# Performance work log

Hardware: AMD Instinct MI355X
Metric: run time of the kernel (lower is better)

## Reference

```python
"""Hybrid decoder trunk (Hymba-style parallel head groups).

Each of DEPTH layers: pre-RMSNorm -> ONE combined input projection whose columns are
partitioned between two head groups that read the same normalised input:
  group A: sliding-window (128) grouped-query attention with learned per-head sinks
           (gpt-oss style) and full-head-dim rotary (theta 1e4), computed in banded blocks;
  group B: multi-head latent attention (DeepSeek-V3 style) with low-rank q / kv compression,
           RMSNorm on the latents and a decoupled shared rotary key, causal over all
           positions, swept in 128-query blocks.
Group outputs are RMS-normalised per group (learned gains), concatenated, and mapped by ONE
output projection; plain residual add; then pre-RMSNorm SwiGLU FFN with residual add.
16 learned meta tokens are prepended before layer 0 and dropped at the end; final RMSNorm.

Inputs: x (BATCH, SEQ, D_MODEL) float32 plus stacked per-layer parameters.
Output: (BATCH, SEQ, D_MODEL).
"""
import jax, jax.numpy as jnp
from jax import lax

D_MODEL = 1024
BATCH = 8
SEQ = 4096
DEPTH = 4

N_META = 16
BLOCK = 128
WINDOW = 128
ROPE_THETA = 10000.0
EPS = 1e-6
NEG = -1e30
SWA_HEADS = 8
SWA_KV_HEADS = 2
SWA_HEAD_DIM = 64
SWA_GROUP = SWA_HEADS // SWA_KV_HEADS
MLA_HEADS = 8
MLA_Q_RANK = 256
MLA_KV_RANK = 128
MLA_NOPE_DIM = 64
MLA_ROPE_DIM = 32
MLA_V_DIM = 64
MLA_QK_DIM = MLA_NOPE_DIM + MLA_ROPE_DIM
SWA_Q_W = SWA_HEADS * SWA_HEAD_DIM
SWA_KV_W = SWA_KV_HEADS * SWA_HEAD_DIM
MLA_OUT_W = MLA_HEADS * MLA_V_DIM
MIX_W = SWA_Q_W + MLA_OUT_W
IN_W = SWA_Q_W + 2 * SWA_KV_W + MLA_Q_RANK + MLA_KV_RANK + MLA_ROPE_DIM
D_FF = -(-8 * D_MODEL // (3 * 256)) * 256


def rmsnorm(x, g):
    xf = x.astype(jnp.float32)
    y = xf * lax.rsqrt(jnp.mean(xf * xf, axis=-1, keepdims=True) + EPS)
    return (y * g.astype(jnp.float32)).astype(x.dtype)


def rope(x, pos):
    d = x.shape[-1]
    inv = ROPE_THETA ** (-jnp.arange(0, d, 2, dtype=jnp.float32) / d)
    ang = pos[:, None] * inv[None, :]
    cos = jnp.cos(ang)[:, None, :]
    sin = jnp.sin(ang)[:, None, :]
    xf = x.astype(jnp.float32)
    x1, x2 = xf[..., : d // 2], xf[..., d // 2:]
    return jnp.concatenate([x1 * cos - x2 * sin, x2 * cos + x1 * sin], -1).astype(x.dtype)


def swa_sink_attention(q, k, v, sinks, key_valid):
    B, T, _, D = q.shape
    nb = T // BLOCK
    qb = q.reshape(B, nb, BLOCK, SWA_KV_HEADS, SWA_GROUP, D)
    kb = k.reshape(B, nb, BLOCK, SWA_KV_HEADS, D)
    vb = v.reshape(B, nb, BLOCK, SWA_KV_HEADS, D)
    prev = lambda a: jnp.concatenate([jnp.zeros_like(a[:, :1]), a[:, :-1]], axis=1)
    kw = jnp.concatenate([prev(kb), kb], axis=2)
    vw = jnp.concatenate([prev(vb), vb], axis=2)
    s = jnp.einsum("bnqhgd,bnkhd->bhgnqk", qb, kw,
                   preferred_element_type=jnp.float32) * (D ** -0.5)
    qpos = jnp.arange(T).reshape(nb, BLOCK)
    kpos = jnp.concatenate([qpos - BLOCK, qpos], axis=1)
    kv_ok = key_valid.reshape(nb, BLOCK)
    kv_ok = jnp.concatenate(
        [jnp.concatenate([jnp.zeros((1, BLOCK), bool), kv_ok[:-1]], 0), kv_ok], 1)
    diff = qpos[:, :, None] - kpos[:, None, :]
    mask = (diff >= 0) & (diff < WINDOW) & kv_ok[:, None, :]
    s = jnp.where(mask, s, NEG)
    sink = jnp.broadcast_to(
        sinks.astype(jnp.float32).reshape(SWA_KV_HEADS, SWA_GROUP)[None, :, :, None, None, None],
        s.shape[:-1] + (1,))
    p = jax.nn.softmax(jnp.concatenate([s, sink], axis=-1), axis=-1)[..., :-1]
    o = jnp.einsum("bhgnqk,bnkhd->bnqhgd", p.astype(v.dtype), vw)
    return o.reshape(B, T, SWA_HEADS * D)


def causal_block_attention(q, k, v, key_valid):
    B, T, H, dqk = q.shape
    nb = T // BLOCK
    scale = dqk ** -0.5
    qb = jnp.moveaxis(q.reshape(B, nb, BLOCK, H, dqk), 1, 0)
    kpos = jnp.arange(T)

    def one_block(args):
        qblk, i = args
        s = jnp.einsum("bqhd,bkhd->bhqk", qblk, k,
                       preferred_element_type=jnp.float32) * scale
        qpos = i * BLOCK + jnp.arange(BLOCK)
        mask = (kpos[None, :] <= qpos[:, None]) & key_valid[None, :]
        p = jax.nn.softmax(jnp.where(mask, s, NEG), axis=-1)
        return jnp.einsum("bhqk,bkhd->bqhd", p.astype(v.dtype), v)

    o = lax.map(one_block, (qb, jnp.arange(nb)))
    return jnp.moveaxis(o, 0, 1).reshape(B, T, H * v.shape[-1])


def setup_inputs(seed: int = 0) -> dict:
    key = jax.random.key(seed)
    ks = jax.random.split(key, 20)
    f32 = jnp.float32
    nrm = lambda k, shape, scale: jax.random.normal(k, shape, f32) * scale
    gain = lambda k, shape: 1.0 + 0.02 * jax.random.normal(k, shape, f32)
    return {
        "x": nrm(ks[0], (BATCH, SEQ, D_MODEL), 1.0),
        "meta_tokens": nrm(ks[1], (N_META, D_MODEL), 1.0),
        "attn_norm": gain(ks[2], (DEPTH, D_MODEL)),
        "w_in": nrm(ks[3], (DEPTH, D_MODEL, IN_W), D_MODEL ** -0.5),
        "q_norm": gain(ks[4], (DEPTH, MLA_Q_RANK)),
        "w_q_up": nrm(ks[5], (DEPTH, MLA_Q_RANK, MLA_HEADS * MLA_QK_DIM), MLA_Q_RANK ** -0.5),
        "kv_norm": gain(ks[6], (DEPTH, MLA_KV_RANK)),
        "w_kv_up": nrm(ks[7], (DEPTH, MLA_KV_RANK, MLA_HEADS * (MLA_NOPE_DIM + MLA_V_DIM)),
                        MLA_KV_RANK ** -0.5),
        "sinks": nrm(ks[8], (DEPTH, SWA_HEADS), 1.0),
        "out_norm_swa": gain(ks[9], (DEPTH, SWA_Q_W)),
        "out_norm_mla": gain(ks[10], (DEPTH, MLA_OUT_W)),
        "w_o": nrm(ks[11], (DEPTH, MIX_W, D_MODEL), MIX_W ** -0.5),
        "ffn_norm": gain(ks[12], (DEPTH, D_MODEL)),
        "w_gate": nrm(ks[13], (DEPTH, D_MODEL, D_FF), D_MODEL ** -0.5),
        "w_up": nrm(ks[14], (DEPTH, D_MODEL, D_FF), D_MODEL ** -0.5),
        "w_down": nrm(ks[15], (DEPTH, D_FF, D_MODEL), D_FF ** -0.5),
        "final_norm": gain(ks[16], (D_MODEL,)),
    }


def reference(x, meta_tokens, attn_norm, w_in, q_norm, w_q_up, kv_norm, w_kv_up, sinks,
              out_norm_swa, out_norm_mla, w_o, ffn_norm, w_gate, w_up, w_down, final_norm):
    B, S, D = x.shape
    front = (-N_META) % BLOCK
    back = (-S) % BLOCK
    T = front + N_META + S + back
    h = jnp.concatenate([
        jnp.zeros((B, front, D), x.dtype),
        jnp.broadcast_to(meta_tokens.astype(x.dtype)[None], (B, N_META, D)),
        x,
        jnp.zeros((B, back, D), x.dtype)], axis=1)
    idx = jnp.arange(T)
    key_valid = (idx >= front) & (idx < front + N_META + S)
    pos = (idx - front).astype(jnp.float32)

    o1 = SWA_Q_W
    o2 = o1 + SWA_KV_W
    o3 = o2 + SWA_KV_W
    o4 = o3 + MLA_Q_RANK
    o5 = o4 + MLA_KV_RANK
    for l in range(DEPTH):
        u = rmsnorm(h, attn_norm[l])
        proj = u @ w_in[l]
        q_a = rope(proj[..., :o1].reshape(B, T, SWA_HEADS, SWA_HEAD_DIM), pos)
        k_a = rope(proj[..., o1:o2].reshape(B, T, SWA_KV_HEADS, SWA_HEAD_DIM), pos)
        v_a = proj[..., o2:o3].reshape(B, T, SWA_KV_HEADS, SWA_HEAD_DIM)
        out_a = swa_sink_attention(q_a, k_a, v_a, sinks[l], key_valid)
        q_b = (rmsnorm(proj[..., o3:o4], q_norm[l]) @ w_q_up[l]).reshape(
            B, T, MLA_HEADS, MLA_QK_DIM)
        kv_b = (rmsnorm(proj[..., o4:o5], kv_norm[l]) @ w_kv_up[l]).reshape(
            B, T, MLA_HEADS, MLA_NOPE_DIM + MLA_V_DIM)
        k_rope = rope(proj[..., o5:][:, :, None, :], pos)
        q_full = jnp.concatenate(
            [q_b[..., :MLA_NOPE_DIM], rope(q_b[..., MLA_NOPE_DIM:], pos)], axis=-1)
        k_full = jnp.concatenate(
            [kv_b[..., :MLA_NOPE_DIM],
             jnp.broadcast_to(k_rope, (B, T, MLA_HEADS, MLA_ROPE_DIM))], axis=-1)
        v_b = kv_b[..., MLA_NOPE_DIM:]
        out_b = causal_block_attention(q_full, k_full, v_b, key_valid)
        mix = jnp.concatenate([rmsnorm(out_a, out_norm_swa[l]),
                               rmsnorm(out_b, out_norm_mla[l])], axis=-1)
        h = h + mix @ w_o[l]
        u = rmsnorm(h, ffn_norm[l])
        h = h + (jax.nn.silu(u @ w_gate[l]) * (u @ w_up[l])) @ w_down[l]

    h = rmsnorm(h, final_norm)
    start = front + N_META
    return h[:, start:start + S]
```

## Files before the change

### kernel.hip

```cpp
#include <hip/hip_runtime.h>
#include <hip/hip_cooperative_groups.h>
#include <cstdio>
#include <cstdint>
namespace cg = cooperative_groups;

constexpr int BATCH = 8, SEQ = 4096, DM = 1024, DEPTH = 4, NMETA = 16, FRONT = 112, TT = 4224;
constexpr int MROWS = BATCH * TT;
constexpr int INW = 1184, INP = 1280, DFF = 2816, GUP = 2 * DFF;
constexpr float RMS_EPS = 1e-6f;
constexpr float LOG2E = 1.4426950408889634f;
constexpr float LOG2_THETA = 13.287712379549449f;
constexpr float INV_2PI = 0.15915494309189535f;

namespace pg8 {
#define PG8_LAS __attribute__((address_space(3)))
typedef unsigned short bf16_t;
typedef short bf16x8 __attribute__((ext_vector_type(8)));
typedef float f32x4 __attribute__((ext_vector_type(4)));
typedef unsigned u32x4 __attribute__((ext_vector_type(4)));
constexpr int BM = 256, BK = 64, HALF = 128, HTB = HALF * BK * 2  , STAGE_BYTES = 8 * HTB, NXCD = 8, WGM = 8;

__host__ __device__ __forceinline__ int lds_byte(int r, int c) { const int st = (r >> 4) * 2 + (c >> 5), rr = r & 15, cc = c & 31, ob = rr * 64 + cc * 2; return st * 1024 + (ob ^ (((ob >> 9) & 1) << 5)); }
__host__ __device__ __forceinline__ void stage_rc(int b, int& R, int& C) { const int st = b / 1024, sb = b % 1024, swz = sb ^ (((sb >> 9) & 1) << 5); R = (st >> 1) * 16 + swz / 64; C = (st & 1) * 32 + (swz % 64) / 2; }
__host__ __device__ __forceinline__ int perm32(int rho) { const int n = rho >> 4, i = rho & 15; return 8 * (i >> 2) + 4 * n + (i & 3); }
// ... 70 lines not shown
                    const float sn = __builtin_amdgcn_sinf(rev), cs = __builtin_amdgcn_cosf(rev); o1[e] = x1[e] * cs - x2[e] * sn; o2[e] = x2[e] * cs + x1[e] * sn; }
#pragma unroll
                for (int b = 0; b < EPI_NB; ++b) { const size_t pr = EPI_PROW(row, b); bf16_t* d; int half;
                    if (pn < 2) { d = qa + pr * 512 + (4 * pn + wc) * 64 + 16 * n + 4 * fq; half = 32; }
                    else if (!is_kr) { d = ka + pr * 128 + wc * 64 + 16 * n + 4 * fq; half = 32; }
                    else { d = kr + pr * 32 + 4 * fq; half = 16; }
                    st_bf16x4(d, o1); st_bf16x4(d + half, o2); }
            }
        } else if (pn == 3) {
            float ss = 0.f;
#pragma unroll
            for (int n = 0; n < 2; ++n) { const int c = 32 * wc + 16 * n + 4 * fq; const f32x4 v = a[0][n] * rs, w = a[1][n] * rs;
#pragma unroll
                for (int b = 0; b < EPI_NB; ++b) st_bf16x4(va + EPI_PROW(row, b) * 128 + c, v);
                st_bf16x4(kvlat + (size_t)row * 128 + c, w); ss += sq4(w); }
            ss += __shfl_xor(ss, 16); ss += __shfl_xor(ss, 32);
            if (fq == 0) ssq_kv[(size_t)row * 4 + wc] = ss;
        } else {
            float ss = 0.f;
#pragma unroll
            for (int bj = 0; bj < 2; ++bj)
#pragma unroll
                for (int n = 0; n < 2; ++n) { const int c = 128 * bj + 32 * wc + 16 * n + 4 * fq; const f32x4 v = a[bj][n] * rs; st_bf16x4(qlat + (size_t)row * 256 + c, v); ss += sq4(v); }
            ss += __shfl_xor(ss, 16); ss += __shfl_xor(ss, 32);
            if (fq == 0) ssq_q[(size_t)row * 4 + wc] = ss;
        }
    }
    __device__ __forceinline__ void operator()(const f32x4 (&acc)[2][2][4][2], const Unit& u, int wr, int wc, int fr, int fq) const { EPI_MAIN_LOOP(row_epi(a_, row, u.pn, wc, fr, fq)) }
};

template <bool META> struct EpiQup {
    static constexpr bool PERM = false, AFTER_DRAIN = false, MIDSCALE = false;
    const float* ssq_q; bf16_t* qm;
    __device__ __forceinline__ void mid(f32x4 (&)[2][2][4][2], const Unit&, int, int, int, int) const {}
    __device__ __forceinline__ void row_epi(const f32x4 (&a)[2][2], int row, int pn, int wc, int fr, int fq) const {
        const float rs = rsq(sum4(ssq_q, row) * (1.0f / 256.0f) + RMS_EPS);
        if (pn < 2) {
#pragma unroll
            for (int bj = 0; bj < 2; ++bj)
#pragma unroll
                for (int n = 0; n < 2; ++n) { const int head = 4 * pn + 2 * bj + (wc >> 1), d = 32 * (wc & 1) + 16 * n + 4 * fq; const f32x4 v = a[bj][n] * rs;
#pragma unroll
                    for (int b = 0; b < EPI_NB; ++b) st_bf16x4(qm + EPI_PROW(row, b) * 768 + head * 96 + d, v); }
        } else {
            const float pos = META ? (float)row : (float)((row & 4095) + NMETA);
#pragma unroll
            for (int n = 0; n < 2; ++n) { const int head = 2 * wc + n; const f32x4 x1 = a[0][n] * rs, x2 = a[1][n] * rs; f32x4 o1, o2;
#pragma unroll
                for (int e = 0; e < 4; ++e) { const float inv = __builtin_amdgcn_exp2f(-(float)(4 * fq + e) * (LOG2_THETA / 16.0f)); const float ang = pos * inv; float rev = ang * INV_2PI; rev = rev - floorf(rev);
                    const float sn = __builtin_amdgcn_sinf(rev), cs = __builtin_amdgcn_cosf(rev); o1[e] = x1[e] * cs - x2[e] * sn; o2[e] = x2[e] * cs + x1[e] * sn; }
#pragma unroll
                for (int b = 0; b < EPI_NB; ++b) { bf16_t* qrow = qm + EPI_PROW(row, b) * 768; st_bf16x4(qrow + head * 96 + 64 + 4 * fq, o1); st_bf16x4(qrow + head * 96 + 80 + 4 * fq, o2); } }
        }
    }
    __device__ __forceinline__ void operator()(const f32x4 (&acc)[2][2][4][2], const Unit& u, int wr, int wc, int fr, int fq) const { EPI_MAIN_LOOP(row_epi(a_, row, u.pn, wc, fr, fq)) }
};

template <bool META> struct EpiKvup {
    static constexpr bool PERM = false, AFTER_DRAIN = false, MIDSCALE = false;
    const float* ssq_kv; bf16_t *kn, *vb;
    __device__ __forceinline__ void mid(f32x4 (&)[2][2][4][2], const Unit&, int, int, int, int) const {}
    __device__ __forceinline__ void row_epi(const f32x4 (&a)[2][2], int row, int pn, int wc, int fr, int fq) const {
        bf16_t* dst = (pn < 2 ? kn : vb) + (pn & 1) * 256;
        const float rs = rsq(sum4(ssq_kv, row) * (1.0f / 128.0f) + RMS_EPS);
#pragma unroll
        for (int bj = 0; bj < 2; ++bj)
#pragma unroll
            for (int n = 0; n < 2; ++n) { const f32x4 v = a[bj][n] * rs;
#pragma unroll
                for (int b = 0; b < EPI_NB; ++b) st_bf16x4(dst + EPI_PROW(row, b) * 512 + 128 * bj + 32 * wc + 16 * n + 4 * fq, v); }
    }
    __device__ __forceinline__ void operator()(const f32x4 (&acc)[2][2][4][2], const Unit& u, int wr, int wc, int fr, int fq) const { EPI_MAIN_LOOP(row_epi(a_, row, u.pn, wc, fr, fq)) }
};

struct EpiResid {
    static constexpr bool PERM = false, AFTER_DRAIN = false;
    float* H; bf16_t* HB; float* hss_out; const float* ssq_o;
    __device__ __forceinline__ void resid_row(const f32x4 (&a)[2][2], int row, float rs, int pn, int wc, int fr, int fq) const {
        float ss = 0.f;
#pragma unroll
        for (int bj = 0; bj < 2; ++bj)
#pragma unroll
            for (int n = 0; n < 2; ++n) { const size_t off = (size_t)row * DM + pn * BM + 128 * bj + 32 * wc + 16 * n + 4 * fq;
                const f32x4 hv = *(const f32x4*)(H + off) + a[bj][n] * rs; *(f32x4*)(H + off) = hv; st_bf16x4(HB + off, hv); ss += sq4(hv); }
        ss += __shfl_xor(ss, 16); ss += __shfl_xor(ss, 32);
        if (fq == 0) hss_out[(size_t)row * 16 + 4 * pn + wc] = ss;
    }
    __device__ __forceinline__ void two_scales(size_t prow, float& f, float& rb) const {
        const f32x4* p = (const f32x4*)(ssq_o + prow * 16); const f32x4 a = p[0], b = p[1], c = p[2], d = p[3];
        const float sa = ((a.x + a.y) + (a.z + a.w)) + ((b.x + b.y) + (b.z + b.w)), sb = ((c.x + c.y) + (c.z + c.w)) + ((d.x + d.y) + (d.z + d.w));
        const float va = sa * (1.0f / 512.0f) + RMS_EPS, vb = sb * (1.0f / 512.0f) + RMS_EPS; f = sqrtf(vb / va); rb = rsq(vb);
    }
};
template <bool META> struct EpiOut : EpiResid {
    static constexpr bool MIDSCALE = true;
    PG8_LAS unsigned char* xlds;
    __device__ __forceinline__ void prep(const Unit& u, int wid, int wr, int lane) const {
        PG8_LAS float* tab = (PG8_LAS float*)(xlds + wid * 1024);
#pragma unroll
        for (int j = 0; j < 2; ++j) { const int idx = lane + 64 * j; const int row = u.pm * BM + (idx >> 6) * HALF + wr * 64 + (idx & 63);
            float f, rb; two_scales((size_t)prow_of(row), f, rb); tab[2 * idx] = f; tab[2 * idx + 1] = rb; }
    }
    __device__ __forceinline__ void mid(f32x4 (&acc)[2][2][4][2], const Unit& u, int wr, int wc, int fr, int fq) const {
        const int wid = wr * 4 + wc; const PG8_LAS float* tab = (const PG8_LAS float*)(xlds + wid * 1024);
#pragma unroll
        for (int ai = 0; ai < 2; ++ai)
#pragma unroll
            for (int m = 0; m < 4; ++m) {
                const float f = tab[2 * (ai * 64 + m * 16 + fr)];
#pragma unroll
                for (int bj = 0; bj < 2; ++bj)
#pragma unroll
                    for (int n = 0; n < 2; ++n) acc[ai][bj][m][n] *= f;
            }
    }
    __device__ __forceinline__ void operator()(const f32x4 (&acc)[2][2][4][2], const Unit& u, int wr, int wc, int fr, int fq) const {
        const PG8_LAS float* tab = (const PG8_LAS float*)(xlds + (wr * 4 + wc) * 1024);
        EPI_MAIN_LOOP(resid_row(a_, row, tab[2 * (ai * 64 + m * 16 + fr) + 1], u.pn, wc, fr, fq))
    }
    __device__ __forceinline__ void mid_row(f32x4 (&a)[2][2], int row) const { float f, rb; two_scales((size_t)(FRONT + row), f, rb);
#pragma unroll
        for (int bj = 0; bj < 2; ++bj)
#pragma unroll
            for (int n = 0; n < 2; ++n) a[bj][n] *= f; }
    __device__ __forceinline__ void row_epi(const f32x4 (&a)[2][2], int row, int pn, int wc, int fr, int fq) const { float f, rb; two_scales((size_t)(FRONT + row), f, rb); resid_row(a, row, rb, pn, wc, fr, fq); }
};
template <bool META> struct EpiDown : EpiResid {
    static constexpr bool MIDSCALE = false;
    __device__ __forceinline__ void mid(f32x4 (&)[2][2][4][2], const Unit&, int, int, int, int) const {}
    __device__ __forceinline__ void row_epi(const f32x4 (&a)[2][2], int row, int pn, int wc, int fr, int fq) const { resid_row(a, row, 1.0f, pn, wc, fr, fq); }
    __device__ __forceinline__ void operator()(const f32x4 (&acc)[2][2][4][2], const Unit& u, int wr, int wc, int fr, int fq) const { EPI_MAIN_LOOP(resid_row(a_, row, 1.0f, u.pn, wc, fr, fq)) }
};

template <bool META> struct EpiGU {
    static constexpr bool PERM = false, AFTER_DRAIN = false, MIDSCALE = false;
    const float* hss; bf16_t* act;
    __device__ __forceinline__ void mid(f32x4 (&)[2][2][4][2], const Unit&, int, int, int, int) const {}
    __device__ __forceinline__ void row_epi(const f32x4 (&a)[2][2], int row, int pn, int wc, int fr, int fq) const {
        const float rs = rsq(sum16(hss, row) * (1.0f / DM) + RMS_EPS);
#pragma unroll
        for (int n = 0; n < 2; ++n) { const f32x4 g = a[0][n] * rs, up = a[1][n] * rs; f32x4 o;
#pragma unroll
            for (int e = 0; e < 4; ++e) o[e] = g[e] * up[e] * __builtin_amdgcn_rcpf(1.0f + __builtin_amdgcn_exp2f(-g[e] * LOG2E));
            st_bf16x4(act + (size_t)row * DFF + 128 * pn + 32 * wc + 16 * n + 4 * fq, o); }
    }
    __device__ __forceinline__ void operator()(const f32x4 (&acc)[2][2][4][2], const Unit& u, int wr, int wc, int fr, int fq) const { EPI_MAIN_LOOP(row_epi(a_, row, u.pn, wc, fr, fq)) }
};

template <class Epi>
__device__ __forceinline__ void skinny_phase(PG8_LAS unsigned char* lds, const bf16_t* A16, const bf16_t* Bt, int K, int NN, const Epi& E) {
    int tid_ = threadIdx.x; asm volatile("" : "+v"(tid_));
    const int tid = tid_, lane = tid & 63, wid = __builtin_amdgcn_readfirstlane(tid >> 6), fr = lane & 15, fq = lane >> 4;
    const int nk = K / 32;
    for (int task = blockIdx.x; task < 4 * NN; task += gridDim.x) {
        const int pn = task >> 2, wc = task & 3;
        f32x4 a[2][2];
#pragma unroll
        for (int bj = 0; bj < 2; ++bj)
#pragma unroll
            for (int n = 0; n < 2; ++n) a[bj][n] = (f32x4){0.f, 0.f, 0.f, 0.f};
        bool scaled = false;
        for (int it = wid; it < nk; it += 8) {
            const int k0 = 32 * it;
            if constexpr (Epi::MIDSCALE) { if (!scaled && k0 >= (K >> 1)) { E.mid_row(a, fr); scaled = true; } }
            const bf16x8 av = *(const bf16x8*)(A16 + (size_t)fr * K + k0 + 8 * fq);
#pragma unroll
            for (int bj = 0; bj < 2; ++bj)
// ... 277 lines not shown
constexpr size_t WS_R = WS_PART + 8 * MiB;
constexpr size_t R_QA = 0, R_KA = R_QA + (size_t)MROWS * 512 * 2, R_VA = R_KA + (size_t)MROWS * 128 * 2, R_QLAT = R_VA + (size_t)MROWS * 128 * 2, R_KVLAT = R_QLAT + (size_t)MROWS * 256 * 2,
                 R_KR = R_KVLAT + (size_t)MROWS * 128 * 2, R_QM = R_KR + (size_t)MROWS * 32 * 2, R_KN = R_QM + (size_t)MROWS * 768 * 2, R_VB = R_KN + (size_t)MROWS * 512 * 2,
                 R_O = R_VB + (size_t)MROWS * 512 * 2, R_END = R_O + (size_t)MROWS * 1024 * 2;
constexpr size_t R_ACT = 0;
static_assert((size_t)MROWS * DFF * 2 <= R_END, "act overlay");
constexpr size_t WS_END = WS_R + R_END;
static_assert(WS_END <= 512 * MiB, "workspace must fit 512 MiB");

struct Args {
    const float *x, *meta, *attn_norm, *w_in, *q_norm, *w_q_up, *kv_norm, *w_kv_up, *sinks, *out_norm_swa, *out_norm_mla, *w_o, *ffn_norm, *w_gate, *w_up, *w_down, *final_norm;
    float* out; unsigned char* ws; int ph_lo, ph_hi;
};

__device__ __forceinline__ unsigned f2bf_u(float f) { unsigned u = __builtin_bit_cast(unsigned, f); return (u + 0x7fffu + ((u >> 16) & 1u)) >> 16; }
__device__ __forceinline__ unsigned pk2(float lo, float hi) { return f2bf_u(lo) | (f2bf_u(hi) << 16); }
__device__ __forceinline__ float wave_sum(float v) {
#pragma unroll
    for (int o = 1; o < 64; o <<= 1) v += __shfl_xor(v, o);
    return v;
}

__device__ __forceinline__ int src_in(int np) { const int pn = np >> 8, bj = (np >> 7) & 1, o = np & 127;
    if (pn < 2) return (4 * pn + (o >> 5)) * 64 + (o & 31) + 32 * bj;
    if (pn == 2) { if (o < 64) return 512 + (o >> 5) * 64 + (o & 31) + 32 * bj; if (o < 80) return 1152 + (o - 64) + 16 * bj; return -1; }
    if (pn == 3) return bj ? 1024 + o : 640 + o;
    return 768 + 128 * bj + o; }
__device__ __forceinline__ int src_qup(int np) { const int pn = np >> 8, op = np & 255;
    if (pn < 2) return (4 * pn + (op >> 6)) * 96 + (op & 63);
    const int bj = op >> 7, o = op & 127; return (o >> 4) * 96 + 64 + (o & 15) + 16 * bj; }
__device__ __forceinline__ int src_kvup(int np) { const int pn = np >> 8, op = np & 255; return (4 * (pn & 1) + (op >> 6)) * 128 + (pn >= 2 ? 64 : 0) + (op & 63); }

template <int MODE>
__device__ __forceinline__ void conv_item(const float* W, const float* W2, const float* gain, const float* gain2, int K, int Nsrc, bf16* WT, LAS float* scr, int item, int nblk, int lane) {
    const int kb = item / nblk, nb = item % nblk, k0 = 64 * kb, n0 = 32 * nb;
    const int np = n0 + (lane & 31);
    int src; float cs = 1.0f; const float* Wp = W;
    if (MODE == 0) { src = src_in(np); if (np < 512) cs = 0.125f * LOG2E; }
    else if (MODE == 1) { src = src_qup(np); cs = 0.10206207261596577f * LOG2E; }
    else if (MODE == 2) src = src_kvup(np);
    else if (MODE == 4) { src = 128 * (np >> 8) + (np & 127); if ((np >> 7) & 1) Wp = W2; }
    else src = np;
#pragma unroll 8
    for (int i = 0; i < 32; ++i) { const int kk = 2 * i + (lane >> 5), k = k0 + kk;
        float g = 1.0f; if (MODE == 3) g = (k < 512) ? gain[k] : gain2[k - 512]; else if (MODE != 5) g = gain[k];
        scr[kk * 33 + (lane & 31)] = (src >= 0) ? Wp[(size_t)k * Nsrc + src] * g * cs : 0.0f; }
    asm volatile("s_waitcnt lgkmcnt(0)" ::: "memory");
    const int c = lane & 7;
#pragma unroll
    for (int j = 0; j < 4; ++j) { const int n = (lane >> 3) + 8 * j; const LAS float* s = scr + (8 * c) * 33 + n;
        pg8::u32x4 o; o.x = pk2(s[0 * 33], s[1 * 33]); o.y = pk2(s[2 * 33], s[3 * 33]); o.z = pk2(s[4 * 33], s[5 * 33]); o.w = pk2(s[6 * 33], s[7 * 33]);
        *(pg8::u32x4*)(WT + (size_t)(n0 + n) * K + k0 + 8 * c) = o; }
    asm volatile("s_waitcnt lgkmcnt(0)" ::: "memory");
}
__device__ __forceinline__ void conv_layer(const Args& a, int l, unsigned char* wbuf, LAS unsigned char* lds) {
    int tid_ = threadIdx.x; asm volatile("" : "+v"(tid_));
    const int lane = tid_ & 63, wave = tid_ >> 6;
    LAS float* scr = (LAS float*)(lds + wave * 16384);
    const int gw = blockIdx.x * NWAVES + wave, NGW = gridDim.x * NWAVES;
    constexpr int I0 = (DM / 64) * (INP / 32), I1 = (256 / 64) * (768 / 32), I2 = (128 / 64) * (1024 / 32), I3 = (DM / 64) * (DM / 32), I4 = (DM / 64) * (GUP / 32), I5 = (DFF / 64) * (DM / 32);
    constexpr int NIT = I0 + I1 + I2 + I3 + I4 + I5;
    for (int it = gw; it < NIT; it += NGW) {
        int r = it;
        if (r < I0) { conv_item<0>(a.w_in + (size_t)l * DM * INW, nullptr, a.attn_norm + l * DM, nullptr, DM, INW, (bf16*)(wbuf + WL_IN), scr, r, INP / 32, lane); continue; } r -= I0;
        if (r < I1) { conv_item<1>(a.w_q_up + (size_t)l * 256 * 768, nullptr, a.q_norm + l * 256, nullptr, 256, 768, (bf16*)(wbuf + WL_Q), scr, r, 768 / 32, lane); continue; } r -= I1;
        if (r < I2) { conv_item<2>(a.w_kv_up + (size_t)l * 128 * 1024, nullptr, a.kv_norm + l * 128, nullptr, 128, 1024, (bf16*)(wbuf + WL_KV), scr, r, 1024 / 32, lane); continue; } r -= I2;
        if (r < I3) { conv_item<3>(a.w_o + (size_t)l * DM * DM, nullptr, a.out_norm_swa + l * 512, a.out_norm_mla + l * 512, DM, DM, (bf16*)(wbuf + WL_O), scr, r, DM / 32, lane); continue; } r -= I3;
        if (r < I4) { conv_item<4>(a.w_gate + (size_t)l * DM * DFF, a.w_up + (size_t)l * DM * DFF, a.ffn_norm + l * DM, nullptr, DM, DFF, (bf16*)(wbuf + WL_GU), scr, r, GUP / 32, lane); continue; } r -= I4;
        conv_item<5>(a.w_down + (size_t)l * DFF * DM, nullptr, nullptr, nullptr, DFF, DM, (bf16*)(wbuf + WL_D), scr, r, DM / 32, lane);
    }
}

__device__ __forceinline__ void init_rows(const Args& a, unsigned char* ws) {
    const int lane = threadIdx.x & 63, wave = threadIdx.x >> 6; const int gw = blockIdx.x * NWAVES + wave, NGW = gridDim.x * NWAVES;
    for (int row = gw; row < MC + NMETA; row += NGW) {
        const bool meta = row >= MC; const int r = meta ? row - MC : row;
        const float* src = meta ? a.meta + (size_t)r * DM : a.x + (size_t)r * DM;
        float* H = (float*)(ws + (meta ? WS_PART + PM_H : WS_H)); bf16* HB = (bf16*)(ws + (meta ? WS_PART + PM_HB : WS_HB)); float* hss = (float*)(ws + WS_PART + (meta ? PM_HSSA : P_HSSA));
        pg8::f32x4 v[4]; float s = 0.f;
#pragma unroll
        for (int j = 0; j < 4; ++j) { v[j] = *((const pg8::f32x4*)src + lane + 64 * j); s += pg8::sq4(v[j]); }
        s = wave_sum(s);
#pragma unroll
        for (int j = 0; j < 4; ++j) { *((pg8::f32x4*)(H + (size_t)r * DM) + lane + 64 * j) = v[j]; pg8::st_bf16x4(HB + (size_t)r * DM + 4 * (lane + 64 * j), v[j]); }
        if (lane < 16) hss[(size_t)r * 16 + lane] = (lane == 0) ? s : 0.f;
    }
}
__device__ __forceinline__ void final_rows(const Args& a, const float* H, const float* hss) {
    const int lane = threadIdx.x & 63, wave = threadIdx.x >> 6; const int gw = blockIdx.x * NWAVES + wave, NGW = gridDim.x * NWAVES;
    for (int o = gw; o < BATCH * SEQ; o += NGW) {
        const int row = o;
        const float rs = pg8::rsq(pg8::sum16(hss, row) * (1.0f / DM) + RMS_EPS);
#pragma unroll
        for (int j = 0; j < 4; ++j) { const pg8::f32x4 v = *((const pg8::f32x4*)(H + (size_t)row * DM) + lane + 64 * j), g = *((const pg8::f32x4*)a.final_norm + lane + 64 * j);
            *((pg8::f32x4*)(a.out + (size_t)o * DM) + lane + 64 * j) = v * rs * g; }
    }
}

constexpr int N_ATT_UNITS = 2 * 17 * 64;
__device__ __forceinline__ void attn_phase(const Args& a, int l, unsigned char* ws, LAS unsigned char* lds) {
    unsigned* ctr = (unsigned*)(ws + WS_CTL) + 64 * l; l &= 3;
    unsigned char* R = ws + WS_R;
    const bf16 *QA = (const bf16*)(R + R_QA), *KA = (const bf16*)(R + R_KA), *VA = (const bf16*)(R + R_VA), *KR = (const bf16*)(R + R_KR), *QM = (const bf16*)(R + R_QM), *KN = (const bf16*)(R + R_KN), *VB = (const bf16*)(R + R_VB);
    bf16* O = (bf16*)(R + R_O); float* ssqO = (float*)(ws + WS_PART + P_SSQO);
    LAS int* qslot = (LAS int*)(lds + att::OFF_Q);
    for (;;) {
        if (threadIdx.x == 0) *qslot = (int)atomicAdd(ctr, 1u);
        __syncthreads();
        const int u = *qslot;
        __syncthreads();
        if (u >= N_ATT_UNITS) break;
        if (u < 17 * 64) {
            const int qb = 16 - u / 64, bh = u % 64, b = bh >> 3, hd = bh & 7;
            att::attn_unit<96, false>(lds, QM + hd * 96, 768, KN + hd * 64, 512, KR, VB + hd * 64, 512, O + 512 + hd * 64, ssqO + 8 + hd, 0.f, b, qb);
        } else {
            const int v = u - 17 * 64; const int qb = 16 - v / 64, bh = v % 64, b = bh >> 3, hq = bh & 7, kv = hq >> 2;
            att::attn_unit<64, true>(lds, QA + hq * 64, 512, KA + kv * 64, 128, nullptr, VA + kv * 64, 128, O + hq * 64, ssqO + hq, a.sinks[l * 8 + hq] * LOG2E, b, qb);
        }
    }
}

#define XB_TMO      128
#define XB_XCNT(j)  (256  + 64 * (j))
#define XB_XSUB(j)  (1280 + 64 * (j))
#define XB_XGEN(j)  (2304 + 64 * (j))
#define XB_TOP      3328
#define XB_TOPGEN   3392
#define XCD_BAR_WORDS 3456
#define XB_SPIN_CAP (1u << 18)

__device__ __forceinline__ unsigned xb_ld(unsigned* p)              { return __hip_atomic_load(p, __ATOMIC_RELAXED, __HIP_MEMORY_SCOPE_AGENT); }
__device__ __forceinline__ unsigned xb_add(unsigned* p, unsigned v) { return __hip_atomic_fetch_add(p, v, __ATOMIC_RELAXED, __HIP_MEMORY_SCOPE_AGENT); }
__device__ __forceinline__ unsigned xb_xcc_id() { return (unsigned)__builtin_amdgcn_s_getreg((3 << 11) | 20) & 0xFu; }
#define XB_SPIN(cond, bar) do { unsigned _sp = 0; while (cond) { __builtin_amdgcn_s_sleep(1); \
    if ((++_sp & 255u) == 0u) { if (xb_ld(&(bar)[XB_TMO])) break; if (_sp > XB_SPIN_CAP) { atomicAdd(&(bar)[XB_TMO], 1u); break; } } } } while (0)

struct XcdBarrier {
    unsigned* bar; unsigned x;
    volatile LAS unsigned* st;
};

__device__ __forceinline__ XcdBarrier xcd_barrier_post(unsigned* bar, volatile LAS unsigned* st) {
    XcdBarrier b; b.bar = bar; b.x = xb_xcc_id(); b.st = st;
    if (threadIdx.x == 0) (void)xb_add(&bar[XB_XCNT(b.x)], 1u);
    return b;
}
__device__ __forceinline__ void xcd_barrier_complete(unsigned* bar, unsigned x, unsigned& nloc, unsigned& nx) {
    const unsigned G = gridDim.x * gridDim.y * gridDim.z;
    unsigned sum, cnt, mine, sp = 0u;
    for (;;) {
        sum = 0u; cnt = 0u; mine = 0u;
#pragma unroll
        for (unsigned j = 0; j < 16; ++j) { const unsigned c = xb_ld(&bar[XB_XCNT(j)]); sum += c; cnt += (c > 0u) ? 1u : 0u; mine = (j == x) ? c : mine; }
        if (sum == G) break;
        __builtin_amdgcn_s_sleep(1);
        if ((++sp & 255u) == 0u) { if (xb_ld(&bar[XB_TMO])) break; if (sp > XB_SPIN_CAP) { atomicAdd(&bar[XB_TMO], 1u); break; } }
    }
    nloc = mine > 0u ? mine : 1u; nx = cnt > 0u ? cnt : 1u;
}

__device__ __forceinline__ void xcd_barrier(const XcdBarrier& b) {
    asm volatile("s_waitcnt vmcnt(0)" ::: "memory");
    __syncthreads();
    if (threadIdx.x == 0) {
        unsigned* bar = b.bar;
        __builtin_amdgcn_s_waitcnt(0);
        unsigned nloc = b.st[0], nx = b.st[1];
        if (nloc == 0u) { xcd_barrier_complete(bar, b.x, nloc, nx); b.st[0] = nloc; b.st[1] = nx; }
        const unsigned old = xb_add(&bar[XB_XSUB(b.x)], 1u);
        const unsigned gen = old / nloc;
        if (old + 1u == (gen + 1u) * nloc) {
            __builtin_amdgcn_fence(__ATOMIC_RELEASE, "agent");
            asm volatile("s_waitcnt vmcnt(0)" ::: "memory");
            const unsigned og = xb_add(&bar[XB_TOP], 1u);
            const unsigned tg = og / nx;
            if (og + 1u == (tg + 1u) * nx) xb_add(&bar[XB_TOPGEN], 1u);
            else XB_SPIN(xb_ld(&bar[XB_TOPGEN]) == tg, bar);
            __builtin_amdgcn_fence(__ATOMIC_ACQUIRE, "agent");
            xb_add(&bar[XB_XGEN(b.x)], 1u);
            asm volatile("s_waitcnt vmcnt(0)" ::: "memory");
        } else {
            XB_SPIN(xb_ld(&bar[XB_XGEN(b.x)]) == gen, bar);
            __builtin_amdgcn_fence(__ATOMIC_ACQUIRE, "agent");
            asm volatile("s_waitcnt vmcnt(0)" ::: "memory");
        }
    }
    __syncthreads();
}

constexpr int CW_BAR = 4096;
constexpr int XB_LDS_OFF = 131072 + 8192;
#ifndef PHM
#define PHM 255
#endif
#ifndef PROBE_DUP
#define PROBE_DUP 0
#endif
#ifndef PROBE_SYNC
#define PROBE_SYNC 0
#endif
__global__ void __launch_bounds__(NTHREADS, 2) fwd_megakernel(Args a) {
    extern __shared__ __attribute__((aligned(16))) unsigned char lds_raw[];
    LAS unsigned char* lds = (LAS unsigned char*)lds_raw;
    cg::grid_group grid = cg::this_grid();
    const int lo = a.ph_lo, hi = a.ph_hi;
    if (threadIdx.x < 2) ((LAS unsigned*)(lds + XB_LDS_OFF))[threadIdx.x] = 0u;
    __syncthreads();
    const XcdBarrier xbar = xcd_barrier_post((unsigned*)(a.ws + WS_CTL) + CW_BAR, (volatile LAS unsigned*)(lds + XB_LDS_OFF));
#define IN_PH(k) (lo <= (k) && (k) < hi)
#define SEAM(k) do { if (IN_PH(k) && IN_PH((k) + 1)) { if ((k) == 0) grid.sync(); else xcd_barrier(xbar); if (PROBE_SYNC) xcd_barrier(xbar); } } while (0)
#define WSL(w) unsigned char* w = a.ws; asm volatile("" : "+s"(w))
    if (IN_PH(0) && (PHM & 1)) { WSL(ws); init_rows(a, ws); conv_layer(a, 0, ws + WS_W, lds); __syncthreads(); }
    SEAM(0);
#pragma unroll 1
    for (int l = 0; l < DEPTH; ++l) {
        const int p = 1 + 6 * l;
        if (IN_PH(p) && (PHM & 2)) {
            { WSL(ws); unsigned char* R = ws + WS_R; unsigned char* wb = ws + WS_W + (size_t)(l & 1) * WBUF; unsigned char* pm_ = ws + WS_PART;
              pg8::EpiIn<true> E{(const float*)(pm_ + PM_HSSA), (bf16*)(R + R_QA), (bf16*)(R + R_KA), (bf16*)(R + R_VA), (bf16*)(pm_ + PM_QLAT), (bf16*)(pm_ + PM_KVLAT), (bf16*)(R + R_KR), (float*)(pm_ + PM_SSQQ), (float*)(pm_ + PM_SSQKV)};
              pg8::skinny_phase(lds, (const bf16*)(pm_ + PM_HB), (const bf16*)(wb + WL_IN), DM, INP / 256, E); }
            WSL(ws); unsigned char* R = ws + WS_R; unsigned char* wb = ws + WS_W + (size_t)(l & 1) * WBUF;
            pg8::Gemm g{(const bf16*)(ws + WS_HB), (const bf16*)(wb + WL_IN), MC, INP, DM, 0}; pg8::OrderCT<MC / 256, INP / 256> S; S.init((int)gridDim.x, (int)blockIdx.x);
            pg8::EpiIn<false> E{(const float*)(ws + WS_PART + P_HSSA), (bf16*)(R + R_QA), (bf16*)(R + R_KA), (bf16*)(R + R_VA), (bf16*)(R + R_QLAT), (bf16*)(R + R_KVLAT), (bf16*)(R + R_KR),
                         (float*)(ws + WS_PART + P_SSQQ), (float*)(ws + WS_PART + P_SSQKV)};
            pg8::gemm_phase<pg8::EpiIn<false>, pg8::OrderCT<MC / 256, INP / 256>, true, true>(lds, g, S, E);
        }
        SEAM(p);
        if (IN_PH(p + 1) && (PHM & 4)) {
            { WSL(ws); unsigned char* R = ws + WS_R; unsigned char* wb = ws + WS_W + (size_t)(l & 1) * WBUF; unsigned char* pm_ = ws + WS_PART;
              pg8::EpiQup<true> E{(const float*)(pm_ + PM_SSQQ), (bf16*)(R + R_QM)}; pg8::skinny_phase(lds, (const bf16*)(pm_ + PM_QLAT), (const bf16*)(wb + WL_Q), 256, 3, E); }
            { WSL(ws); unsigned char* R = ws + WS_R; unsigned char* wb = ws + WS_W + (size_t)(l & 1) * WBUF;
              pg8::Gemm g{(const bf16*)(R + R_QLAT), (const bf16*)(wb + WL_Q), MC, 768, 256, 0}; pg8::OrderCT<MC / 256, 3> S; S.init((int)gridDim.x, (int)blockIdx.x);
              pg8::EpiQup<false> E{(const float*)(ws + WS_PART + P_SSQQ), (bf16*)(R + R_QM)}; pg8::gemm_phase<pg8::EpiQup<false>, pg8::OrderCT<MC / 256, 3>, true, true>(lds, g, S, E); }
            { WSL(ws); unsigned char* R = ws + WS_R; unsigned char* wb = ws + WS_W + (size_t)(l & 1) * WBUF; unsigned char* pm_ = ws + WS_PART;
              pg8::EpiKvup<true> E{(const float*)(pm_ + PM_SSQKV), (bf16*)(R + R_KN), (bf16*)(R + R_VB)}; pg8::skinny_phase(lds, (const bf16*)(pm_ + PM_KVLAT), (const bf16*)(wb + WL_KV), 128, 4, E); }
            { WSL(ws); unsigned char* R = ws + WS_R; unsigned char* wb = ws + WS_W + (size_t)(l & 1) * WBUF;
              pg8::Gemm g{(const bf16*)(R + R_KVLAT), (const bf16*)(wb + WL_KV), MC, 1024, 128, 0}; pg8::OrderCT<MC / 256, 4> S; S.init((int)gridDim.x, (int)blockIdx.x);
              pg8::EpiKvup<false> E{(const float*)(ws + WS_PART + P_SSQKV), (bf16*)(R + R_KN), (bf16*)(R + R_VB)}; pg8::gemm_phase<pg8::EpiKvup<false>, pg8::OrderCT<MC / 256, 4>, true, true>(lds, g, S, E); }
        }
        SEAM(p + 1);
        if (IN_PH(p + 2) && (PHM & 8)) { WSL(ws); if (l + 1 < DEPTH) { conv_layer(a, l + 1, ws + WS_W + (size_t)((l + 1) & 1) * WBUF, lds); __syncthreads(); } attn_phase(a, l, ws, lds); if (PROBE_DUP & 8) attn_phase(a, l + 4, ws, lds); }
        SEAM(p + 2);
        if (IN_PH(p + 3) && (PHM & 16)) {
            { WSL(ws); unsigned char* R = ws + WS_R; unsigned char* wb = ws + WS_W + (size_t)(l & 1) * WBUF; unsigned char* pm_ = ws + WS_PART;
              pg8::EpiOut<true> E; E.H = (float*)(pm_ + PM_H); E.HB = (bf16*)(pm_ + PM_HB); E.hss_out = (float*)(pm_ + PM_HSSB); E.ssq_o = (const float*)(pm_ + P_SSQO); E.xlds = lds;
              pg8::skinny_phase(lds, (const bf16*)(R + R_O) + (size_t)FRONT * 1024, (const bf16*)(wb + WL_O), DM, 4, E); }
            WSL(ws); unsigned char* R = ws + WS_R; unsigned char* wb = ws + WS_W + (size_t)(l & 1) * WBUF;
            pg8::Gemm g{(const bf16*)(R + R_O), (const bf16*)(wb + WL_O), MC, DM, DM, 1}; pg8::OrderCT<MC / 256, 4> S; S.init((int)gridDim.x, (int)blockIdx.x);
            pg8::EpiOut<false> E; E.H = (float*)(ws + WS_H); E.HB = (bf16*)(ws + WS_HB); E.hss_out = (float*)(ws + WS_PART + P_HSSB); E.ssq_o = (const float*)(ws + WS_PART + P_SSQO); E.xlds = lds + pg8::STAGE_BYTES;
            pg8::gemm_phase<pg8::EpiOut<false>, pg8::OrderCT<MC / 256, 4>, true, true>(lds, g, S, E);
        }
        SEAM(p + 3);
        if (IN_PH(p + 4) && (PHM & 32)) {
            { WSL(ws); unsigned char* wb = ws + WS_W + (size_t)(l & 1) * WBUF; unsigned char* pm_ = ws + WS_PART;
              pg8::EpiGU<true> E{(const float*)(pm_ + PM_HSSB), (bf16*)(pm_ + PM_ACT)}; pg8::skinny_phase(lds, (const bf16*)(pm_ + PM_HB), (const bf16*)(wb + WL_GU), DM, GUP / 256, E); }
            WSL(ws); unsigned char* R = ws + WS_R; unsigned char* wb = ws + WS_W + (size_t)(l & 1) * WBUF;
            pg8::Gemm g{(const bf16*)(ws + WS_HB), (const bf16*)(wb + WL_GU), MC, GUP, DM, 0}; pg8::OrderCT<MC / 256, GUP / 256> S; S.init((int)gridDim.x, (int)blockIdx.x);
            pg8::EpiGU<false> E{(const float*)(ws + WS_PART + P_HSSB), (bf16*)(R + R_ACT)};
            pg8::gemm_phase<pg8::EpiGU<false>, pg8::OrderCT<MC / 256, GUP / 256>, true, true>(lds, g, S, E);
        }
        SEAM(p + 4);
        if (IN_PH(p + 5) && (PHM & 64)) {
            { WSL(ws); unsigned char* wb = ws + WS_W + (size_t)(l & 1) * WBUF; unsigned char* pm_ = ws + WS_PART;
              pg8::EpiDown<true> E; E.H = (float*)(pm_ + PM_H); E.HB = (bf16*)(pm_ + PM_HB); E.hss_out = (float*)(pm_ + PM_HSSA); E.ssq_o = nullptr;
              pg8::skinny_phase(lds, (const bf16*)(pm_ + PM_ACT), (const bf16*)(wb + WL_D), DFF, 4, E); }
            WSL(ws); unsigned char* R = ws + WS_R; unsigned char* wb = ws + WS_W + (size_t)(l & 1) * WBUF;
            pg8::Gemm g{(const bf16*)(R + R_ACT), (const bf16*)(wb + WL_D), MC, DM, DFF, 0}; pg8::OrderCT<MC / 256, 4> S; S.init((int)gridDim.x, (int)blockIdx.x);
            pg8::EpiDown<false> E; E.H = (float*)(ws + WS_H); E.HB = (bf16*)(ws + WS_HB); E.hss_out = (float*)(ws + WS_PART + P_HSSA); E.ssq_o = nullptr;
            pg8::gemm_phase<pg8::EpiDown<false>, pg8::OrderCT<MC / 256, 4>, true, true>(lds, g, S, E);
        }
        SEAM(p + 5);
    }
    if (IN_PH(1 + 6 * DEPTH) && (PHM & 128)) { WSL(ws); final_rows(a, (const float*)(ws + WS_H), (const float*)(ws + WS_PART + P_HSSA)); }
#undef IN_PH
#undef SEAM
#undef WSL
}
constexpr int N_PHASES = 2 + 6 * DEPTH;

#ifndef MK_SPLIT
#define MK_SPLIT 0
#endif
extern "C" void kernel_launch(void* const* d_in, const int* in_sizes, int n_in, void* d_out, int out_size, void* d_ws, size_t ws_size, hipStream_t stream) {
    static int grid = 0;
    if (grid == 0) {
        if (n_in != 17 || ws_size < WS_END) { fprintf(stderr, "kernel_launch: need 17 inputs and >= %zu bytes of workspace; got n_in %d, ws %zu\n", (size_t)WS_END, n_in, ws_size); grid = -1; return; }
        int dev = 0, cus = 0, per_cu = 0;
        hipGetDevice(&dev); hipDeviceGetAttribute(&cus, hipDeviceAttributeMultiprocessorCount, dev);
        if (hipFuncSetAttribute((const void*)fwd_megakernel, hipFuncAttributeMaxDynamicSharedMemorySize, LDS_BYTES) != hipSuccess) { fprintf(stderr, "kernel_launch: hipFuncSetAttribute failed\n"); grid = -1; return; }
        if (hipOccupancyMaxActiveBlocksPerMultiprocessor(&per_cu, (const void*)fwd_megakernel, NTHREADS, LDS_BYTES) != hipSuccess || per_cu < 1) { fprintf(stderr, "kernel_launch: occupancy query says %d\n", per_cu); per_cu = 1; }
        (void)hipGetLastError();
        grid = cus * 1;
    }
    if (grid < 0) return;
    hipMemsetAsync((char*)d_ws + WS_CTL, 0, CTL_BYTES, stream);
    Args a{};
    const float** f = (const float**)&a;
    for (int i = 0; i < 17; ++i) f[i] = (const float*)d_in[i];
    a.out = (float*)d_out; a.ws = (unsigned char*)d_ws;
#if MK_SPLIT
    for (int ph = 0; ph < N_PHASES; ++ph) { a.ph_lo = ph; a.ph_hi = ph + 1; hipLaunchKernelGGL(fwd_megakernel, dim3(grid), dim3(NTHREADS), LDS_BYTES, stream, a); }
#else
    a.ph_lo = 0; a.ph_hi = N_PHASES;
    void* args[] = {&a};
    hipError_t e = hipLaunchCooperativeKernel((const void*)fwd_megakernel, dim3(grid), dim3(NTHREADS), args, LDS_BYTES, stream);
    if (e != hipSuccess) fprintf(stderr, "cooperative launch failed: %s (grid %d)\n", hipGetErrorString(e), grid);
#endif
}
```

Measured before the change: 5.708 ms.

## Keep residual stream in bf16 only and partition attention queues per XCD

The fp32 residual copy H is removed. Residual adds now read the bf16 HB copy, add the projection output and write bf16 back. init_rows and final_rows use HB as well, which cuts global read and write traffic in every residual epilogue. Attention work is split into eight per-XCD atomic queues, grouped so each XCD handles a fixed head index, with work stealing across queues once a block's own queue is empty. This trades residual accumulation precision, which now rounds to bf16 after each layer, for less memory traffic and better L2 locality, and relies on the extra counters being laid out and reset correctly in the control area.

```diff
diff --git a/kernel.hip b/kernel.hip
--- a/kernel.hip
+++ b/kernel.hip
@@ -176,7 +176,8 @@
         for (int bj = 0; bj < 2; ++bj)
 #pragma unroll
             for (int n = 0; n < 2; ++n) { const size_t off = (size_t)row * DM + pn * BM + 128 * bj + 32 * wc + 16 * n + 4 * fq;
-                const f32x4 hv = *(const f32x4*)(H + off) + a[bj][n] * rs; *(f32x4*)(H + off) = hv; st_bf16x4(HB + off, hv); ss += sq4(hv); }
+                const u32x2 hw = *(const u32x2*)(HB + off); f32x4 hv; hv[0] = __builtin_bit_cast(float, hw.x << 16); hv[1] = __builtin_bit_cast(float, hw.x & 0xffff0000u); hv[2] = __builtin_bit_cast(float, hw.y << 16); hv[3] = __builtin_bit_cast(float, hw.y & 0xffff0000u);
+                hv = hv + a[bj][n] * rs; st_bf16x4(HB + off, hv); ss += sq4(hv); }
         ss += __shfl_xor(ss, 16); ss += __shfl_xor(ss, 32);
         if (fq == 0) hss_out[(size_t)row * 16 + 4 * pn + wc] = ss;
     }
@@ -620,42 +621,50 @@
         for (int j = 0; j < 4; ++j) { v[j] = *((const pg8::f32x4*)src + lane + 64 * j); s += pg8::sq4(v[j]); }
         s = wave_sum(s);
 #pragma unroll
-        for (int j = 0; j < 4; ++j) { *((pg8::f32x4*)(H + (size_t)r * DM) + lane + 64 * j) = v[j]; pg8::st_bf16x4(HB + (size_t)r * DM + 4 * (lane + 64 * j), v[j]); }
+        for (int j = 0; j < 4; ++j) { pg8::st_bf16x4(HB + (size_t)r * DM + 4 * (lane + 64 * j), v[j]); }
         if (lane < 16) hss[(size_t)r * 16 + lane] = (lane == 0) ? s : 0.f;
     }
 }
-__device__ __forceinline__ void final_rows(const Args& a, const float* H, const float* hss) {
+__device__ __forceinline__ void final_rows(const Args& a, const bf16* HBf, const float* hss) {
     const int lane = threadIdx.x & 63, wave = threadIdx.x >> 6; const int gw = blockIdx.x * NWAVES + wave, NGW = gridDim.x * NWAVES;
     for (int o = gw; o < BATCH * SEQ; o += NGW) {
         const int row = o;
         const float rs = pg8::rsq(pg8::sum16(hss, row) * (1.0f / DM) + RMS_EPS);
 #pragma unroll
-        for (int j = 0; j < 4; ++j) { const pg8::f32x4 v = *((const pg8::f32x4*)(H + (size_t)row * DM) + lane + 64 * j), g = *((const pg8::f32x4*)a.final_norm + lane + 64 * j);
+        for (int j = 0; j < 4; ++j) { const pg8::u32x2 hw = *((const pg8::u32x2*)(HBf + (size_t)row * DM) + lane + 64 * j); pg8::f32x4 v; v[0] = __builtin_bit_cast(float, hw.x << 16); v[1] = __builtin_bit_cast(float, hw.x & 0xffff0000u); v[2] = __builtin_bit_cast(float, hw.y << 16); v[3] = __builtin_bit_cast(float, hw.y & 0xffff0000u);
+            const pg8::f32x4 g = *((const pg8::f32x4*)a.final_norm + lane + 64 * j);
             *((pg8::f32x4*)(a.out + (size_t)o * DM) + lane + 64 * j) = v * rs * g; }
     }
 }
 
 constexpr int N_ATT_UNITS = 2 * 17 * 64;
 __device__ __forceinline__ void attn_phase(const Args& a, int l, unsigned char* ws, LAS unsigned char* lds) {
-    unsigned* ctr = (unsigned*)(ws + WS_CTL) + 64 * l; l &= 3;
+    const int lq = l; l &= 3;
     unsigned char* R = ws + WS_R;
     const bf16 *QA = (const bf16*)(R + R_QA), *KA = (const bf16*)(R + R_KA), *VA = (const bf16*)(R + R_VA), *KR = (const bf16*)(R + R_KR), *QM = (const bf16*)(R + R_QM), *KN = (const bf16*)(R + R_KN), *VB = (const bf16*)(R + R_VB);
     bf16* O = (bf16*)(R + R_O); float* ssqO = (float*)(ws + WS_PART + P_SSQO);
     LAS int* qslot = (LAS int*)(lds + att::OFF_Q);
-    for (;;) {
-        if (threadIdx.x == 0) *qslot = (int)atomicAdd(ctr, 1u);
-        __syncthreads();
-        const int u = *qslot;
-        __syncthreads();
-        if (u >= N_ATT_UNITS) break;
-        if (u < 17 * 64) {
-            const int qb = 16 - u / 64, bh = u % 64, b = bh >> 3, hd = bh & 7;
-            att::attn_unit<96, false>(lds, QM + hd * 96, 768, KN + hd * 64, 512, KR, VB + hd * 64, 512, O + 512 + hd * 64, ssqO + 8 + hd, 0.f, b, qb);
-        } else {
-            const int v = u - 17 * 64; const int qb = 16 - v / 64, bh = v % 64, b = bh >> 3, hq = bh & 7, kv = hq >> 2;
-            att::attn_unit<64, true>(lds, QA + hq * 64, 512, KA + kv * 64, 128, nullptr, VA + kv * 64, 128, O + hq * 64, ssqO + hq, a.sinks[l * 8 + hq] * LOG2E, b, qb);
-        }
-    }
+    const unsigned xcc = ((unsigned)__builtin_amdgcn_s_getreg((3 << 11) | 20) & 0xFu) & 7u;
+    unsigned* ctr = (unsigned*)(ws + WS_CTL) + 64 * lq + 8 * 64 * (int)xcc;
+    constexpr int PER_X = N_ATT_UNITS / 8;
+    for (int pass = 0; pass < 8; ++pass) {
+        const unsigned x = (xcc + (unsigned)pass) & 7u; unsigned* c = (unsigned*)(ws + WS_CTL) + 64 * lq + 8 * 64 * (int)x;
+        for (;;) {
+            if (threadIdx.x == 0) *qslot = (int)atomicAdd(c, 1u);
+            __syncthreads();
+            const int u = *qslot;
+            __syncthreads();
+            if (u >= PER_X) break;
+            if (u < PER_X / 2) {
+                const int bh = 8 * (u / 17) + (int)x, qb = 16 - u % 17, b = bh >> 3, hd = bh & 7;
+                att::attn_unit<96, false>(lds, QM + hd * 96, 768, KN + hd * 64, 512, KR, VB + hd * 64, 512, O + 512 + hd * 64, ssqO + 8 + hd, 0.f, b, qb);
+            } else {
+                const int v = u - PER_X / 2; const int bh = 8 * (v / 17) + (int)x, qb = 16 - v % 17, b = bh >> 3, hq = bh & 7, kv = hq >> 2;
+                att::attn_unit<64, true>(lds, QA + hq * 64, 512, KA + kv * 64, 128, nullptr, VA + kv * 64, 128, O + hq * 64, ssqO + hq, a.sinks[l * 8 + hq] * LOG2E, b, qb);
+            }
+        }
+    }
+    (void)ctr;
 }
 
 #define XB_TMO      128
@@ -809,7 +818,7 @@
         }
         SEAM(p + 5);
     }
-    if (IN_PH(1 + 6 * DEPTH) && (PHM & 128)) { WSL(ws); final_rows(a, (const float*)(ws + WS_H), (const float*)(ws + WS_PART + P_HSSA)); }
+    if (IN_PH(1 + 6 * DEPTH) && (PHM & 128)) { WSL(ws); final_rows(a, (const bf16*)(ws + WS_HB), (const float*)(ws + WS_PART + P_HSSA)); }
 #undef IN_PH
 #undef SEAM
 #undef WSL
```

Measured after the change: 5.398 ms. 5.4% less time.
